# Optimization experiments

Hardware: AMD Instinct MI355X
Metric: run time of the kernel (lower is better)

The kernel has to match this reference:

```python
import jax, jax.numpy as jnp
from jax import lax
import numpy as np

D_MODEL = 1024
BATCH = 4
SEQ = 4096
DEPTH = 2
DEC_BATCH = 8
DEC_SEQ = 32

CHUNK = 64
D_A = D_MODEL
CONV_A_W = 3
D_B = D_MODEL
CONV_B_W = 4
LRU_BLOCKS = 8
LRU_BW = D_B // LRU_BLOCKS
LRU_C = 8.0
D_C = D_MODEL
C_HEADS = 8
C_HD = D_C // C_HEADS
PEER_HEADS = 8
PEER_DQ = 256
PEER_DH = PEER_DQ // 2
N_KEYS = 128
N_EXPERTS = N_KEYS * N_KEYS
PEER_TOPK = 16
PEER_BLOCK = 128
ALPHA = (2.0 * DEPTH) ** 0.25
BETA = (8.0 * DEPTH) ** -0.25
LN_EPS = 1e-5
RMS_EPS = 1e-6
IN_SPLITS = (D_A, D_A, D_A, D_B, D_B, D_C, D_C, D_C, D_C, D_MODEL, D_MODEL, D_MODEL)
IN_COLS = sum(IN_SPLITS)


def layer_norm(x, g, b):
    xf = x.astype(jnp.float32)
    mu = jnp.mean(xf, axis=-1, keepdims=True)
    var = jnp.mean(jnp.square(xf - mu), axis=-1, keepdims=True)
    return ((xf - mu) * lax.rsqrt(var + LN_EPS) * g + b).astype(x.dtype)


def causal_dwconv(u, past, w):
    width = w.shape[0]
    t_len = u.shape[1]
    full = jnp.concatenate([past.astype(u.dtype), u], axis=1)
    y = sum(full[:, k:k + t_len] * w[k] for k in range(width))
    return y, full[:, full.shape[1] - (width - 1):]


def rg_lru(x, w_a, b_a, w_x, b_x, lam, h0):
    bsz, t_len, _ = x.shape
    xf = x.astype(jnp.float32)
    xb = xf.reshape(bsz, t_len, LRU_BLOCKS, LRU_BW)
    r = jax.nn.sigmoid(jnp.einsum('btni,nij->btnj', xb, w_a).reshape(bsz, t_len, D_B) + b_a)
    gi = jax.nn.sigmoid(jnp.einsum('btni,nij->btnj', xb, w_x).reshape(bsz, t_len, D_B) + b_x)
    log_a = -LRU_C * r * jax.nn.softplus(-lam.astype(jnp.float32))
    a = jnp.exp(log_a)
    u = jnp.sqrt(-jnp.expm1(2.0 * log_a)) * (gi * xf)
    u = u.at[:, 0].add(a[:, 0] * h0.astype(jnp.float32))

    def combine(left, right):
        a1, b1 = left
        a2, b2 = right
        return a1 * a2, a2 * b1 + b2

    _, h = lax.associative_scan(combine, (a, u), axis=1)
    return h.astype(x.dtype), h[:, -1].astype(x.dtype)


def hgrn2_chunk(s0, blk):
    q, k, v, logf = blk
    l_len = q.shape[1]
    b = jnp.cumsum(logf, axis=1)
    mask = jnp.tril(jnp.ones((l_len, l_len), dtype=bool))
    diff = b[:, :, None] - b[:, None, :]
    decay = jnp.exp(jnp.where(mask[None, :, :, None, None], diff, -jnp.inf))
    att = jnp.einsum('bthd,bshd,btshd->bhts', q, k, decay)
    o = (jnp.einsum('bthd,bhde->bthe', q * jnp.exp(b), s0)
         + jnp.einsum('bhts,bshe->bthe', att, v))
    b_last = b[:, -1]
    s_new = (jnp.exp(b_last)[..., None] * s0
             + jnp.einsum('bshd,bshe->bhde', k * jnp.exp(b_last[:, None] - b), v))
    return s_new, o


def hgrn2(q, k, v, logf, s0):
    bsz, t_len, nh, _ = q.shape
    l_len = min(CHUNK, t_len)
    n_chunks = t_len // l_len

    def to_chunks(t):
        return t.reshape(bsz, n_chunks, l_len, nh, t.shape[-1]).swapaxes(0, 1)

    s_t, o = lax.scan(hgrn2_chunk, s0, (to_chunks(q), to_chunks(k), to_chunks(v), to_chunks(logf)))
    o = o.swapaxes(0, 1).reshape(bsz, t_len, nh, o.shape[-1])
    return o, s_t


def peer_block(xt, wq, keys, u_tab, v_tab):
    n = xt.shape[0]
    q = (xt @ wq).reshape(n, PEER_HEADS, 2, PEER_DH)
    s = jnp.einsum('nhpd,hpkd->nhpk', q, keys).astype(jnp.float32)
    sv, si = lax.top_k(s, PEER_TOPK)
    cand = (sv[:, :, 0, :, None] + sv[:, :, 1, None, :]).reshape(n, PEER_HEADS, PEER_TOPK * PEER_TOPK)
    cid = (si[:, :, 0, :, None] * N_KEYS + si[:, :, 1, None, :]).reshape(n, PEER_HEADS, PEER_TOPK * PEER_TOPK)
    top_s, top_p = lax.top_k(cand, PEER_TOPK)
    expert = jnp.take_along_axis(cid, top_p, axis=-1)
    g = jax.nn.softmax(top_s, axis=-1)
    h = jax.nn.gelu(jnp.einsum('nd,nhkd->nhk', xt, u_tab[expert]), approximate=False)
    return jnp.einsum('nhk,nhkd->nd', (g * h).astype(xt.dtype), v_tab[expert])


def peer(x, wq, keys, u_tab, v_tab):
    bsz, t_len, d = x.shape
    n = bsz * t_len
    blk = PEER_BLOCK if n % PEER_BLOCK == 0 else n
    xt = x.reshape(n // blk, blk, d)
    out = lax.map(lambda t: peer_block(t, wq, keys, u_tab, v_tab), xt)
    return out.reshape(bsz, t_len, d)


def trunk_layer(x, past_a, past_b, h0, s0, lb, w_in, b_in, conv_a_w, conv_b_w, conv_b_b,
                lru_wa, lru_ba, lru_wx, lru_bx, lru_lambda, hgrn_norm_g, w_out_a, w_out_b,
                w_out_c, w_o, ln1_g, ln1_b, peer_wq, peer_keys, peer_u, peer_v, ln2_g, ln2_b):
    bsz, t_len, _ = x.shape
    z = x @ w_in + b_in
    split_points = np.cumsum(IN_SPLITS)[:-1].tolist()
    a_b, a_c, a_x, b_x, b_g, c_q, c_f, c_i, c_g, g_a, g_b, g_c = jnp.split(z, split_points, axis=-1)

    conv_a, new_a = causal_dwconv(a_c * a_x, past_a, conv_a_w)
    y_a = (a_b * conv_a) @ w_out_a

    conv_b, new_b = causal_dwconv(b_x, past_b, conv_b_w)
    lru_out, h_t = rg_lru(conv_b + conv_b_b, lru_wa, lru_ba, lru_wx, lru_bx, lru_lambda, h0)
    y_b = (jax.nn.gelu(b_g, approximate=False) * lru_out) @ w_out_b

    def heads(t):
        return t.astype(jnp.float32).reshape(bsz, t_len, C_HEADS, C_HD)

    lb_h = lb.reshape(C_HEADS, C_HD)
    f = lb_h + (1.0 - lb_h) * jax.nn.sigmoid(heads(c_f))
    o, s_t = hgrn2(jax.nn.silu(heads(c_q)), 1.0 - f, heads(c_i), jnp.log(f), s0.astype(jnp.float32))
    o = o * lax.rsqrt(jnp.mean(jnp.square(o), axis=-1, keepdims=True) + RMS_EPS) * hgrn_norm_g
    o = o * jax.nn.silu(heads(c_g))
    y_c = o.reshape(bsz, t_len, D_C).astype(x.dtype) @ w_out_c

    merged = jax.nn.sigmoid(g_a) * y_a + jax.nn.sigmoid(g_b) * y_b + jax.nn.sigmoid(g_c) * y_c
    x = layer_norm(ALPHA * x + merged @ w_o, ln1_g, ln1_b)
    x = layer_norm(ALPHA * x + peer(x, peer_wq, peer_keys, peer_u, peer_v), ln2_g, ln2_b)
    return x, new_a, new_b, h_t, s_t.astype(x.dtype)


def setup_inputs(seed: int = 0) -> dict:
    key = jax.random.key(seed)
    ks = jax.random.split(key, 32)
    nrm = jax.random.normal
    f32 = jnp.float32
    a0 = jax.random.uniform(ks[15], (DEPTH, D_B), f32, 0.9, 0.999)
    a_root = a0 ** (1.0 / LRU_C)
    lru_lambda = jnp.log(a_root) - jnp.log1p(-a_root)
    return {
        'x_prompt': nrm(ks[0], (BATCH, SEQ, D_MODEL), f32),
        'x_sample': nrm(ks[1], (DEC_BATCH, DEC_SEQ, D_MODEL), f32),
        'state_conv_a': nrm(ks[2], (DEPTH, DEC_BATCH, CONV_A_W - 1, D_A), f32),
        'state_conv_b': nrm(ks[3], (DEPTH, DEC_BATCH, CONV_B_W - 1, D_B), f32),
        'state_lru': 0.5 * nrm(ks[4], (DEPTH, DEC_BATCH, D_B), f32),
        'state_hgrn': 0.5 * nrm(ks[5], (DEPTH, DEC_BATCH, C_HEADS, C_HD, C_HD), f32),
        'w_in': nrm(ks[6], (DEPTH, D_MODEL, IN_COLS), f32) * D_MODEL ** -0.5,
        'b_in': 0.02 * nrm(ks[7], (DEPTH, IN_COLS), f32),
        'conv_a_w': nrm(ks[8], (DEPTH, CONV_A_W, D_A), f32) * CONV_A_W ** -0.5,
        'conv_b_w': nrm(ks[9], (DEPTH, CONV_B_W, D_B), f32) * CONV_B_W ** -0.5,
        'conv_b_b': 0.02 * nrm(ks[10], (DEPTH, D_B), f32),
        'lru_wa': nrm(ks[11], (DEPTH, LRU_BLOCKS, LRU_BW, LRU_BW), f32) * LRU_BW ** -0.5,
        'lru_ba': 0.02 * nrm(ks[12], (DEPTH, D_B), f32),
        'lru_wx': nrm(ks[13], (DEPTH, LRU_BLOCKS, LRU_BW, LRU_BW), f32) * LRU_BW ** -0.5,
        'lru_bx': 0.02 * nrm(ks[14], (DEPTH, D_B), f32),
        'lru_lambda': lru_lambda,
        'hgrn_lb_logits': 0.5 * nrm(ks[16], (DEPTH, D_C), f32),
        'hgrn_norm_g': 1.0 + 0.05 * nrm(ks[17], (DEPTH, C_HD), f32),
        'w_out_a': nrm(ks[18], (DEPTH, D_A, D_MODEL), f32) * D_A ** -0.5,
        'w_out_b': nrm(ks[19], (DEPTH, D_B, D_MODEL), f32) * D_B ** -0.5,
        'w_out_c': nrm(ks[20], (DEPTH, D_C, D_MODEL), f32) * D_C ** -0.5,
        'w_o': nrm(ks[21], (DEPTH, D_MODEL, D_MODEL), f32) * (BETA * D_MODEL ** -0.5),
        'ln1_g': 1.0 + 0.05 * nrm(ks[22], (DEPTH, D_MODEL), f32),
        'ln1_b': 0.02 * nrm(ks[23], (DEPTH, D_MODEL), f32),
        'peer_wq': nrm(ks[24], (DEPTH, D_MODEL, PEER_HEADS * PEER_DQ), f32) * D_MODEL ** -0.5,
        'peer_keys': nrm(ks[25], (DEPTH, PEER_HEADS, 2, N_KEYS, PEER_DH), f32) * PEER_DH ** -0.5,
        'peer_u': nrm(ks[26], (DEPTH, N_EXPERTS, D_MODEL), f32) * D_MODEL ** -0.5,
        'peer_v': nrm(ks[27], (DEPTH, N_EXPERTS, D_MODEL), f32) * (BETA * PEER_HEADS ** -0.5),
        'ln2_g': 1.0 + 0.05 * nrm(ks[28], (DEPTH, D_MODEL), f32),
        'ln2_b': 0.02 * nrm(ks[29], (DEPTH, D_MODEL), f32),
    }


def reference(x_prompt, x_sample, state_conv_a, state_conv_b, state_lru, state_hgrn,
              w_in, b_in, conv_a_w, conv_b_w, conv_b_b, lru_wa, lru_ba, lru_wx, lru_bx,
              lru_lambda, hgrn_lb_logits, hgrn_norm_g, w_out_a, w_out_b, w_out_c, w_o,
              ln1_g, ln1_b, peer_wq, peer_keys, peer_u, peer_v, ln2_g, ln2_b):
    p = jax.nn.softmax(hgrn_lb_logits.astype(jnp.float32), axis=0)
    lbs = jnp.cumsum(p, axis=0) - p[0]
    xp, xs = x_prompt, x_sample
    bp = xp.shape[0]
    pa_l, pb_l, ph_l, ps_l = [], [], [], []
    sa_l, sb_l, sh_l, ss_l = [], [], [], []
    for l in range(DEPTH):
        lp = (w_in[l], b_in[l], conv_a_w[l], conv_b_w[l], conv_b_b[l], lru_wa[l], lru_ba[l],
              lru_wx[l], lru_bx[l], lru_lambda[l], hgrn_norm_g[l], w_out_a[l], w_out_b[l],
              w_out_c[l], w_o[l], ln1_g[l], ln1_b[l], peer_wq[l], peer_keys[l], peer_u[l],
              peer_v[l], ln2_g[l], ln2_b[l])
        xp, pa, pb, ph, ps = trunk_layer(
            xp,
            jnp.zeros((bp, CONV_A_W - 1, D_A), xp.dtype),
            jnp.zeros((bp, CONV_B_W - 1, D_B), xp.dtype),
            jnp.zeros((bp, D_B), xp.dtype),
            jnp.zeros((bp, C_HEADS, C_HD, C_HD), xp.dtype),
            lbs[l], *lp)
        xs, sa, sb, sh, ss = trunk_layer(
            xs, state_conv_a[l], state_conv_b[l], state_lru[l], state_hgrn[l], lbs[l], *lp)
        pa_l.append(pa); pb_l.append(pb); ph_l.append(ph); ps_l.append(ps)
        sa_l.append(sa); sb_l.append(sb); sh_l.append(sh); ss_l.append(ss)
    return (xp, xs,
            jnp.stack(pa_l), jnp.stack(pb_l), jnp.stack(ph_l), jnp.stack(ps_l),
            jnp.stack(sa_l), jnp.stack(sb_l), jnp.stack(sh_l), jnp.stack(ss_l))
```

## Files before the change

kernel.hip:

```cpp
#include <hip/hip_runtime.h>
#include <hip/hip_bf16.h>
#include <hip/hip_cooperative_groups.h>
#include <cstdio>
namespace cg = cooperative_groups;

typedef unsigned short bfu;
using bf16x8 = __attribute__((ext_vector_type(8))) short;
using f32x4 = __attribute__((ext_vector_type(4))) float;
#define DEVI __device__ __forceinline__

constexpr float ALPHA = 1.41421356237f;
constexpr int NCOL = 12288;

constexpr size_t O_WIN = 0;
constexpr size_t O_WOA = O_WIN + 25165824;
constexpr size_t O_WOB = O_WOA + 2097152;
constexpr size_t O_WOC = O_WOB + 2097152;
constexpr size_t O_WO = O_WOC + 2097152;
constexpr size_t O_WQ = O_WO + 2097152;
constexpr size_t O_KEYS = O_WQ + 4194304;
constexpr size_t O_LRU = O_KEYS + 524288;
constexpr size_t O_UTB = O_LRU + 524288;
constexpr size_t O_VTB = O_UTB + 33554432;
constexpr size_t O_LBS = O_VTB + 33554432;
// ... 201 lines not shown
    for (int i = 0; i < 4; ++i) {
      int r = ty + i * 16;
      float4 v = *reinterpret_cast<const float4*>(src + (long)(r0 + r) * C + c0 + tx * 4);
      float* tp = tile + r * 65 + tx * 4;
      tp[0] = v.x; tp[1] = v.y; tp[2] = v.z; tp[3] = v.w;
    }
  }
  __syncthreads();
  {
    int c = tid >> 2, rs = (tid & 3) * 16;
    unsigned pk[8];
#pragma unroll
    for (int i = 0; i < 8; ++i) {
      unsigned lo = f2b(tile[(rs + 2 * i) * 65 + c]);
      unsigned hi = f2b(tile[(rs + 2 * i + 1) * 65 + c]);
      pk[i] = lo | (hi << 16);
    }
    uint4* dp = reinterpret_cast<uint4*>(dst + (long)(c0 + c) * R + r0 + rs);
    dp[0] = make_uint4(pk[0], pk[1], pk[2], pk[3]);
    dp[1] = make_uint4(pk[4], pk[5], pk[6], pk[7]);
  }
}
DEVI void convert_chunk(const float* __restrict__ src, bfu* __restrict__ dst, int tid) {
  int o = tid * 8;
  float4 a = *reinterpret_cast<const float4*>(src + o);
  float4 b = *reinterpret_cast<const float4*>(src + o + 4);
  uint4 r;
  r.x = f2b(a.x) | ((unsigned)f2b(a.y) << 16);
  r.y = f2b(a.z) | ((unsigned)f2b(a.w) << 16);
  r.z = f2b(b.x) | ((unsigned)f2b(b.y) << 16);
  r.w = f2b(b.z) | ((unsigned)f2b(b.w) << 16);
  *reinterpret_cast<uint4*>(dst + o) = r;
}

typedef float f32x2 __attribute__((ext_vector_type(2)));
constexpr float U_SCALE = 64.f, V_SCALE = 8.f;
DEVI void convert_chunk_fp8(const float* __restrict__ src, unsigned char* __restrict__ dst, float scale, int tid) {
  int o = tid * 16;
  uint4 r;
  unsigned rr[4];
#pragma unroll
  for (int q = 0; q < 4; ++q) {
    float4 a = *reinterpret_cast<const float4*>(src + o + q * 4);
    int p = __builtin_amdgcn_cvt_pk_fp8_f32(a.x * scale, a.y * scale, 0, false);
    p = __builtin_amdgcn_cvt_pk_fp8_f32(a.z * scale, a.w * scale, p, true);
    rr[q] = (unsigned)p;
  }
  r = make_uint4(rr[0], rr[1], rr[2], rr[3]);
  *reinterpret_cast<uint4*>(dst + o) = r;
}

DEVI void phase_prep(const Params& P, int l, char* smem) {
  const int tid = ltid();
  char* ws = P.ws;
  float* tile = reinterpret_cast<float*>(smem);
  const int NT_WIN = 3072, NT_SQ = 256, NT_WQ = 512, NT_LRU = 64;
  const int T0 = NT_WIN, T1 = T0 + 4 * NT_SQ, T2 = T1 + NT_WQ, T3 = T2 + NT_LRU;
  const int C0 = T3 + 128, C1 = C0 + 4096, C2 = C1 + 4096;
  const int X0 = C2;
  const int L0 = X0 + (l == 0 ? 8 : 0);
  for (int id = blockIdx.x; id < L0; id += gridDim.x) {
    if (id < T0) {
      int tr = id / 192, tc = id % 192;
      transpose_tile(P.in[6] + (long)l * 1024 * 12288, (bfu*)(ws + O_WIN), 1024, 12288, tr * 64, tc * 64, tile, tid);
    } else if (id < T1) {
      int q = id - T0, w = q >> 8, t = q & 255;
      const float* src = P.in[18 + w] + (long)l * 1048576;
      bfu* dst = (bfu*)(ws + (w == 0 ? O_WOA : w == 1 ? O_WOB : w == 2 ? O_WOC : O_WO));
      transpose_tile(src, dst, 1024, 1024, (t >> 4) * 64, (t & 15) * 64, tile, tid);
    } else if (id < T2) {
      int q = id - T1;
      transpose_tile(P.in[24] + (long)l * 2097152, (bfu*)(ws + O_WQ), 1024, 2048, (q >> 5) * 64, (q & 31) * 64, tile, tid);
    } else if (id < T3) {
      int q = id - T2, mtx = q >> 2, t = q & 3, g = mtx >> 3, nb = mtx & 7;
      const float* src = P.in[g == 0 ? 11 : 13] + (long)l * 131072 + nb * 16384;
      transpose_tile(src, (bfu*)(ws + O_LRU) + mtx * 16384, 128, 128, (t >> 1) * 64, (t & 1) * 64, tile, tid);
    } else if (id < C0) {
      int q = id - T3;
      convert_chunk(P.in[25] + (long)l * 262144 + (long)q * 2048, (bfu*)(ws + O_KEYS) + (long)q * 2048, tid);
    } else if (id < C1) {
      int q = id - C0;
      convert_chunk_fp8(P.in[26] + (long)l * 16777216 + (long)q * 4096, (unsigned char*)(ws + O_UTB) + (long)q * 4096, U_SCALE, tid);
    } else if (id < C2) {
      int q = id - C1;
      convert_chunk_fp8(P.in[27] + (long)l * 16777216 + (long)q * 4096, (unsigned char*)(ws + O_VTB) + (long)q * 4096, V_SCALE, tid);
    } else {
      int q = id - X0;
      int c = (q & 3) * 256 + tid, ll = q >> 2;
      float a0 = P.in[16][c], a1 = P.in[16][1024 + c];
      float mx = fmaxf(a0, a1);
      float e0 = __expf(a0 - mx), e1 = __expf(a1 - mx);
      float p1 = e1 / (e0 + e1);
      float* lbs = (float*)(ws + O_LBS);
      lbs[ll * 1024 + c] = (ll == 0) ? 0.f : p1;
    }
  }
}

DEVI void phase_xcopy(const Params& P) {
  const int tid = ltid();
  bfu* xb = (bfu*)(P.ws + O_XB);
  for (int it = blockIdx.x; it < 16640; it += gridDim.x) {
    TokInfo ti = tokinfo(it);
    const float* src = ti.sample ? P.in[1] + (long)(ti.seq * 32 + ti.t) * 1024 : P.in[0] + (long)(ti.seq * 4096 + ti.t) * 1024;
    float* dst = xrow(P, it);
    int c = tid * 4;
    float4 v = *reinterpret_cast<const float4*>(src + c);
    *reinterpret_cast<float4*>(dst + c) = v;
    uint2 r;
    r.x = f2b(v.x) | ((unsigned)f2b(v.y) << 16);
    r.y = f2b(v.z) | ((unsigned)f2b(v.w) << 16);
    *reinterpret_cast<uint2*>(xb + (long)it * 1024 + c) = r;
  }
}

DEVI void phase_inproj(const Params& P, int l, int pass, char* smem) {
  const int tid = ltid();
  const int ntok = pass ? 8192 : 8448, base = pass ? 8448 : 0;
  const int nM = ntok / 128, nN = 96;
  const bfu* xb = (const bfu*)wsp(P, O_XB) + (long)base * 1024;
  const bfu* wT = (const bfu*)wsp(P, O_WIN);
  bfu* z = (bfu*)wsp(P, O_Z);
  const float* bin = P.in[7] + l * NCOL;
  for (int id = blockIdx.x; id < nM * nN; id += gridDim.x) {
    int pm, pn; tile_rc(id, nM, nN, pm, pn);
    f32x4 acc[4][4]; ZERO_ACC(acc);
    gemm_core(acc, xb + (long)pm * 128 * 1024, 1024, wT + (long)pn * 128 * 1024, 1024, 1024, smem, tid);
    epi_store_bf16(acc, bin + pn * 128, z + (long)pm * 128 * NCOL + pn * 128, NCOL, smem, tid);
  }
}

DEVI void load4bf(const bfu* p, float (&o)[4]) {
  uint2 v = *reinterpret_cast<const uint2*>(p);
  o[0] = __uint_as_float(v.x << 16); o[1] = __uint_as_float(v.x & 0xFFFF0000u);
  o[2] = __uint_as_float(v.y << 16); o[3] = __uint_as_float(v.y & 0xFFFF0000u);
}
DEVI void store4bf(bfu* p, const float (&v)[4]) {
  uint2 r;
  r.x = f2b(v[0]) | ((unsigned)f2b(v[1]) << 16);
  r.y = f2b(v[2]) | ((unsigned)f2b(v[3]) << 16);
  *reinterpret_cast<uint2*>(p) = r;
}
DEVI void ld4f(const float* p, float (&o)[4]) {
  float4 v = *reinterpret_cast<const float4*>(p);
  o[0] = v.x; o[1] = v.y; o[2] = v.z; o[3] = v.w;
}
DEVI void mixab_row4(const Params& P, int l, int base, int lt0, int tid) {
  const int it0 = base + lt0;
  const TokInfo ti = tokinfo(it0);
  const int T = ti.sample ? 32 : 4096;
  const int t0 = ti.t;
  const bfu* z = (const bfu*)(P.ws + O_Z);
  const int c = tid * 4;
  {
// ... 165 lines not shown
      bfu* bp = US + ((2 * w + mi) * 16 + fq * 4) * 128 + fr;
#pragma unroll
      for (int n = 0; n < 8; ++n)
#pragma unroll
        for (int j = 0; j < 4; ++j) bp[j * 128 + n * 16] = f2b(acc[mi][n][j]);
    }
  } else {
    long sb = ((long)((l * 8 + ci.seqi) * 8 + h)) << 14;
    const float* S0 = P.in[5] + sb;
    float* So = P.out + OUT_HGS + sb;
#pragma unroll
    for (int mi = 0; mi < 2; ++mi)
#pragma unroll
      for (int n = 0; n < 8; ++n) {
        __builtin_amdgcn_sched_barrier(0);
        int e0 = (2 * w + mi) * 16 + fq * 4, dd = n * 16 + fr;
        float4 s0 = *reinterpret_cast<const float4*>(S0 + dd * 128 + e0);
        float dcl = decl[dd];
        float4 r;
        r.x = dcl * s0.x + acc[mi][n][0]; r.y = dcl * s0.y + acc[mi][n][1];
        r.z = dcl * s0.z + acc[mi][n][2]; r.w = dcl * s0.w + acc[mi][n][3];
        *reinterpret_cast<float4*>(So + dd * 128 + e0) = r;
      }
  }
}

DEVI void phase2(const Params& P, int l, int pass, char* smem) {
  const int tid = ltid();
  const int ntok = pass ? 8192 : 8448, base = pass ? 8448 : 0;
  const int nck = pass ? 128 : 136;
  const int nH = nck * 8;
  const int total = nH + ntok / 4;
  for (int id = blockIdx.x; id < total; id += gridDim.x) {
    if (id < nH) h1_item(P, l, id >> 3, id & 7, smem, tid);
    else mixab_row4(P, l, base, (id - nH) * 4, tid);
  }
}

DEVI void gate_tile(const Params& P, int l, int pm, int q, char* smem, int tid) {
  const int nb = q >> 1, hb = q & 1;
  const bfu* cb = (const bfu*)(P.ws + O_CB);
  const bfu* A = cb + (long)pm * 128 * 1024 + nb * 128;
  const bfu* Wa = (const bfu*)(P.ws + O_LRU) + nb * 16384 + hb * 64 * 128;
  const bfu* Wx = Wa + 8 * 16384;
  float* au0 = (float*)(P.ws + O_AU);
  float* au1 = au0 + (long)8448 * 1024;
  const float* ba = P.in[12] + l * 1024;
  const float* bx = P.in[14] + l * 1024;
  const float* lam = P.in[15] + l * 1024;
  f32x4 acc[4][4]; ZERO_ACC(acc);
  gemm_core_t<1>(acc, A, 1024, Wa, 128, 128, smem, tid, Wx);
  epi_stage_f32(acc, smem, tid);
  const float* T = reinterpret_cast<const float*>(smem);
#pragma unroll 4
  for (int q = 0; q < 8; ++q) {
    const int id = tid + 256 * q, row = id >> 4, g4 = id & 15;
    const int cl = g4 * 4, wcc = cl >> 5, c32 = cl & 31;
    const long grow = (long)pm * 128 + row;
    const int col = nb * 128 + hb * 64 + cl;
    float4 rp = *reinterpret_cast<const float4*>(T + row * 128 + wcc * 64 + c32);
    float4 gp = *reinterpret_cast<const float4*>(T + row * 128 + wcc * 64 + 32 + c32);
    float xv[4], bav[4], bxv[4], lmv[4];
    load4bf(cb + grow * 1024 + col, xv);
    ld4f(ba + col, bav); ld4f(bx + col, bxv); ld4f(lam + col, lmv);
    const float rpa[4] = {rp.x, rp.y, rp.z, rp.w}, gpa[4] = {gp.x, gp.y, gp.z, gp.w};
    float av[4], uv[4];
#pragma unroll
    for (int i = 0; i < 4; ++i) {
      float r = sigmoidf_(rpa[i] + bav[i]);
      float gi = sigmoidf_(gpa[i] + bxv[i]);
      float a = __expf(-8.f * log1pf(__expf(-lmv[i])) * r);
      av[i] = a;
      uv[i] = sqrtf(fmaxf(1.f - a * a, 0.f)) * gi * xv[i];
    }
    *reinterpret_cast<float4*>(au0 + grow * 1024 + col) = make_float4(av[0], av[1], av[2], av[3]);
    *reinterpret_cast<float4*>(au1 + grow * 1024 + col) = make_float4(uv[0], uv[1], uv[2], uv[3]);
  }
}
DEVI void h2_item(const Params& P, int l, int pass, int item, int tid) {
  const int sh = item >> 6, blk = item & 63;
  const int idx = blk * 256 + tid, e = idx >> 7, d = idx & 127;
  bfu* US = (bfu*)(P.ws + O_US) + ((long)sh * 64 << 14) + idx;
  const float* dec = (const float*)(P.ws + O_DEC) + (long)sh * 64 * 128 + d;
  float S = 0.f;
  for (int c0 = 0; c0 < 64; c0 += 8) {
    float u[8], dc[8];
#pragma unroll
    for (int i = 0; i < 8; ++i) { u[i] = b2f(US[(long)(c0 + i) << 14]); dc[i] = dec[(c0 + i) * 128]; }
#pragma unroll
    for (int i = 0; i < 8; ++i) { US[(long)(c0 + i) << 14] = f2b(S); S = dc[i] * S + u[i]; }
  }
  const int sl = sh >> 3, h = sh & 7, b = pass * 2 + sl;
  P.out[OUT_HGP + (((long)((l * 4 + b) * 8 + h)) << 14) + d * 128 + e] = S;
}
DEVI void phase3(const Params& P, int l, int pass, char* smem) {
  const int tid = ltid();
  const int ntok = pass ? 8192 : 8448;
  const int nG = (ntok / 128) * 16, nH2 = 1024;
  for (int id = blockIdx.x; id < nG + nH2; id += gridDim.x) {
    if (id < nG) gate_tile(P, l, id >> 4, id & 15, smem, tid);
    else h2_item(P, l, pass, id - nG, tid);
  }
}

DEVI void lsum_item(const Params& P, int tile, int cg4, int tid) {
  const int w = tid >> 6, lane = tid & 63;
  const int ch = (cg4 * 4 + w) * 64 + lane;
  const float* a0 = (const float*)(P.ws + O_AU) + (long)tile * 128 * 1024 + ch;
  const float* u0 = a0 + (long)8448 * 1024;
  float A = 1.f, H = 0.f;
  for (int r0 = 0; r0 < 128; r0 += 16) {
    float av[16], uv[16];
#pragma unroll
    for (int i = 0; i < 16; ++i) { av[i] = a0[(long)(r0 + i) * 1024]; uv[i] = u0[(long)(r0 + i) * 1024]; }
#pragma unroll
    for (int i = 0; i < 16; ++i) { H = av[i] * H + uv[i]; A *= av[i]; }
  }
  float* ls = (float*)(P.ws + O_LSUM) + (long)tile * 2048;
  ls[ch] = A; ls[1024 + ch] = H;
}

DEVI void h3_item(const Params& P, int l, int ck, int h, char* smem, int tid) {
  const ChunkInfo ci = chunkinfo(ck);
  const int lane = tid & 63, w = tid >> 6, fr = lane & 15, fq = lane >> 4;
  bfu* QT = (bfu*)smem;
  bfu* KT = QT + 64 * 136;
  bfu* AT = KT + 64 * 136;
  bfu* BS = AT + 64 * 72;
  float* bmid = (float*)(BS + 128 * 72);
  const int d = tid & 127, hf = tid >> 7, L = ci.L, Lh = L >> 1;
  const float lb = ((const float*)(P.ws + O_LBS))[l * 1024 + h * 128 + d];
  const bfu* Z = (const bfu*)(P.ws + O_Z);
  const bfu* zqb = Z + (long)ci.lt0 * NCOL + 5 * 1024 + h * 128;
  __syncthreads();
  {
    uint4 vq[4], vf[4], vi[4];
#pragma unroll
    for (int q = 0; q < 4; ++q) {
      const int idx = tid + 256 * q;
      const int sr = (idx & 15) | (((idx >> 8) & 3) << 4), c16 = ((idx >> 4) & 3) | (((idx >> 6) & 3) << 2);
      if (sr < L) {
        const bfu* rp = zqb + (long)sr * NCOL + c16 * 8;
        vq[q] = *reinterpret_cast<const uint4*>(rp);
        vf[q] = *reinterpret_cast<const uint4*>(rp + 1024);
        vi[q] = *reinterpret_cast<const uint4*>(rp + 2048);
      } else { vq[q] = make_uint4(0, 0, 0, 0); vf[q] = vq[q]; vi[q] = vq[q]; }
    }
#pragma unroll
    for (int q = 0; q < 4; ++q) {
      const int idx = tid + 256 * q;
      const int sr = (idx & 15) | (((idx >> 8) & 3) << 4), c16 = ((idx >> 4) & 3) | (((idx >> 6) & 3) << 2);
      *reinterpret_cast<uint4*>(QT + sr * 136 + c16 * 8) = vq[q];
      *reinterpret_cast<uint4*>(KT + sr * 136 + c16 * 8) = vf[q];
      const unsigned vv[4] = {vi[q].x, vi[q].y, vi[q].z, vi[q].w};
#pragma unroll
      for (int i = 0; i < 4; ++i) {
        BS[(c16 * 8 + 2 * i) * 72 + sr] = (bfu)(vv[i] & 0xFFFFu);
        BS[(c16 * 8 + 2 * i + 1) * 72 + sr] = (bfu)(vv[i] >> 16);
      }
    }
  }
  __syncthreads();
  if (hf == 0) {
    float rel = 0.f;
#pragma unroll 8
    for (int t = Lh - 1; t >= 0; --t) {
      float f = lb + (1.f - lb) * sigmoidf_(b2f(KT[t * 136 + d]));
      float q = siluf_(b2f(QT[t * 136 + d]));
      QT[t * 136 + d] = f2b(q * __expf(fminf(rel, 80.f)));
      KT[t * 136 + d] = f2b((1.f - f) * __expf(-rel));
      rel -= __logf(f);
// ... 70 lines not shown
      int e2 = tid >> 1, dd0 = (tid & 1) * 32;
#pragma unroll
      for (int q4 = 0; q4 < 4; ++q4) {
        uint4 v = *reinterpret_cast<const uint4*>(src + e2 * 128 + sl * 64 + dd0 + q4 * 8);
        const float* bm = bmid + sl * 64 + dd0 + q4 * 8;
        unsigned vv[4] = {v.x, v.y, v.z, v.w};
        unsigned rr[4];
#pragma unroll
        for (int i = 0; i < 4; ++i) {
          float lo = __uint_as_float(vv[i] << 16) * __expf(bm[2 * i]);
          float hi = __uint_as_float(vv[i] & 0xFFFF0000u) * __expf(bm[2 * i + 1]);
          rr[i] = f2b(lo) | ((unsigned)f2b(hi) << 16);
        }
        *reinterpret_cast<uint4*>(BS + e2 * 72 + dd0 + q4 * 8) = make_uint4(rr[0], rr[1], rr[2], rr[3]);
      }
    } else {
      const float* S0 = P.in[5] + (((long)((l * 8 + ci.seqi) * 8 + h)) << 14);
#pragma unroll 4
      for (int dd = hf * 32; dd < hf * 32 + 32; ++dd)
        BS[d * 72 + dd] = f2b(S0[(sl * 64 + dd) * 128 + d] * __expf(bmid[sl * 64 + dd]));
    }
    __syncthreads();
#pragma unroll
    for (int kk = 0; kk < 2; ++kk) {
#pragma unroll
      for (int n = 0; n < 8; ++n) {
        bf16x8 b = *reinterpret_cast<const bf16x8*>(BS + (n * 16 + fr) * 72 + kk * 32 + fq * 8);
        o[n] = __builtin_amdgcn_mfma_f32_16x16x32_bf16(aq[sl * 2 + kk], b, o[n], 0, 0, 0);
      }
    }
  }
  float rinv[4];
#pragma unroll
  for (int j = 0; j < 4; ++j) {
    float ss = 0.f;
#pragma unroll
    for (int n = 0; n < 8; ++n) ss += o[n][j] * o[n][j];
    ss += __shfl_xor(ss, 1); ss += __shfl_xor(ss, 2); ss += __shfl_xor(ss, 4); ss += __shfl_xor(ss, 8);
    rinv[j] = rsqrtf(ss * (1.f / 128.f) + 1e-6f);
  }
  const float* ng = P.in[17] + l * 128;
  bfu* UC = (bfu*)(P.ws + O_UC);
#pragma unroll
  for (int n = 0; n < 8; ++n)
#pragma unroll
    for (int j = 0; j < 4; ++j) {
      int t = 16 * w + fq * 4 + j, e = n * 16 + fr;
      if (t < L) {
        float g = b2f(QT[t * 136 + e]);
        UC[(long)(ci.lt0 + t) * 1024 + h * 128 + e] = f2b(o[n][j] * rinv[j] * ng[e] * siluf_(g));
      }
    }
}
DEVI void phase4(const Params& P, int l, int pass, char* smem) {
  const int tid = ltid();
  const int nck = pass ? 128 : 136;
  const int nH = nck * 8;
  const int nL = 64 * 4;
  for (int id = blockIdx.x; id < nH + nL; id += gridDim.x) {
    if (id < nH) h3_item(P, l, id >> 3, id & 7, smem, tid);
    else { int q = id - nH; lsum_item(P, q >> 2, q & 3, tid); }
  }
}

DEVI void phase5(const Params& P, int l, int pass) {
  const int tid = ltid();
  const int ntok = pass ? 8192 : 8448, base = pass ? 8448 : 0;
  const int nItems = (ntok / 128) * 4;
  const int w = tid >> 6, lane = tid & 63;
  const float* AU0 = (const float*)(P.ws + O_AU);
  const float* AU1 = AU0 + (long)8448 * 1024;
  const float* LS = (const float*)(P.ws + O_LSUM);
  const bfu* Z = (const bfu*)(P.ws + O_Z);
  bfu* UB = (bfu*)(P.ws + O_UB);
  for (int id = blockIdx.x; id < nItems; id += gridDim.x) {
    const int tile = id >> 2, ch = ((id & 3) * 4 + w) * 64 + lane;
    const int lt0 = tile * 128;
    const TokInfo t0 = tokinfo(base + lt0);
    float hcur = 0.f;
    if (!t0.sample) {
      int jf = tile - (t0.t >> 7);
#pragma unroll 4
      for (int i = jf; i < tile; ++i) hcur = LS[(long)i * 2048 + ch] * hcur + LS[(long)i * 2048 + 1024 + ch];
    }
    for (int r0 = 0; r0 < 128; r0 += 8) {
      float av[8], uv[8], gv[8];
#pragma unroll
      for (int i = 0; i < 8; ++i) {
        long row = lt0 + r0 + i;
        av[i] = AU0[row * 1024 + ch]; uv[i] = AU1[row * 1024 + ch];
        gv[i] = b2f(Z[row * NCOL + 4 * 1024 + ch]);
      }
#pragma unroll
      for (int i = 0; i < 8; ++i) {
        int r = r0 + i;
        if (t0.sample && (r & 31) == 0) hcur = P.in[4][(long)(l * 8 + t0.seq + (r >> 5)) * 1024 + ch];
        hcur = av[i] * hcur + uv[i];
        UB[(long)(lt0 + r) * 1024 + ch] = f2b(geluf_(gv[i]) * hcur);
        if (t0.sample && (r & 31) == 31) P.out[OUT_LRS + (long)(l * 8 + t0.seq + (r >> 5)) * 1024 + ch] = hcur;
      }
    }
    if (!t0.sample && t0.t + 128 == 4096) P.out[OUT_LRP + (long)(l * 4 + t0.seq) * 1024 + ch] = hcur;
  }
}

template <int BR>
DEVI void p6_branch(const Params& P, int pm, int pn, float* macc, char* smem, int tid) {
  asm volatile("" : "+s"(pm), "+s"(pn));
  const bfu* Z = (const bfu*)(P.ws + O_Z);
  bfu* M = (bfu*)(P.ws + O_CB);
  const bfu* A = (const bfu*)(P.ws + (BR == 0 ? O_UA : BR == 1 ? O_UB : O_UC)) + (long)pm * 128 * 1024;
  const bfu* B = (const bfu*)(P.ws + (BR == 0 ? O_WOA : BR == 1 ? O_WOB : O_WOC)) + (long)pn * 128 * 1024;
  f32x4 acc[4][4]; ZERO_ACC(acc);
  gemm_core(acc, A, 1024, B, 1024, 1024, smem, tid);
  epi_stage_f32(acc, smem, tid);
  const float* T = reinterpret_cast<const float*>(smem);
#pragma unroll 8
  for (int q = 0; q < 16; ++q) {
    const int id = tid + 256 * q, row = id >> 5, c4 = id & 31;
    const long grow = (long)pm * 128 + row;
    const int gcol = pn * 128 + c4 * 4;
    float4 a = *reinterpret_cast<const float4*>(T + row * 128 + c4 * 4);
    float g[4];
    load4bf(Z + grow * NCOL + (9 + BR) * 1024 + gcol, g);
    float v[4] = {sigmoidf_(g[0]) * a.x, sigmoidf_(g[1]) * a.y, sigmoidf_(g[2]) * a.z, sigmoidf_(g[3]) * a.w};
    if (BR > 0) {
      float4 mo = *reinterpret_cast<const float4*>(macc + grow * 1024 + gcol);
      v[0] += mo.x; v[1] += mo.y; v[2] += mo.z; v[3] += mo.w;
    }
    if (BR < 2) *reinterpret_cast<float4*>(macc + grow * 1024 + gcol) = make_float4(v[0], v[1], v[2], v[3]);
    else store4bf(M + grow * 1024 + gcol, v);
  }
}
DEVI void phase6(const Params& P, int l, int pass, char* smem) {
  const int tid = ltid();
  const int ntok = pass ? 8192 : 8448;
  const int nM = ntok / 128, nN = 8;
  const bfu* Z = (const bfu*)(P.ws + O_Z);
  bfu* M = (bfu*)(P.ws + O_CB);
  for (int id = blockIdx.x; id < nM * nN; id += gridDim.x) {
    int pm, pn; tile_rc_m(id, nM, nN, pm, pn);
    float* macc = (float*)(P.ws + O_AU);
    p6_branch<0>(P, pm, pn, macc, smem, tid);
    p6_branch<1>(P, pm, pn, macc, smem, tid);
    p6_branch<2>(P, pm, pn, macc, smem, tid);
  }
}

DEVI void phase7(const Params& P, int l, int pass, char* smem) {
  const int tid = ltid();
  const int ntok = pass ? 8192 : 8448, base = pass ? 8448 : 0;
  const int nM = ntok / 128, nN = 8;
  const bfu* M = (const bfu*)wsp(P, O_CB);
  const bfu* W = (const bfu*)wsp(P, O_WO);
  float* pre = (float*)wsp(P, O_PRE);
// ... 12 lines not shown
        float4 xx = *reinterpret_cast<const float4*>(xrow(P, base + grow) + gcol);
        *reinterpret_cast<float4*>(pre + (long)grow * 1024 + gcol) =
            make_float4(ALPHA * xx.x + a.x, ALPHA * xx.y + a.y, ALPHA * xx.z + a.z, ALPHA * xx.w + a.w);
      }
    }
  }
}

DEVI void phase8(const Params& P, int l, int pass) {
  const int tid = ltid();
  const int ntok = pass ? 8192 : 8448, base = pass ? 8448 : 0;
  const int w = tid >> 6, lane = tid & 63;
  const float* pre = (const float*)wsp(P, O_PRE);
  const float* g = P.in[22] + l * 1024;
  const float* b = P.in[23] + l * 1024;
  bfu* xb = (bfu*)wsp(P, O_XB);
  for (int id = blockIdx.x; id < ntok / 4; id += gridDim.x) {
    int lt = id * 4 + w, it = base + lt;
    const float* src = pre + (long)lt * 1024;
    float v[16];
#pragma unroll
    for (int q = 0; q < 4; ++q) {
      float4 t = *reinterpret_cast<const float4*>(src + q * 256 + lane * 4);
      v[q * 4] = t.x; v[q * 4 + 1] = t.y; v[q * 4 + 2] = t.z; v[q * 4 + 3] = t.w;
    }
    float s = 0.f;
#pragma unroll
    for (int i = 0; i < 16; ++i) s += v[i];
    float mu = wave_sum(s) * (1.f / 1024.f);
    float ss = 0.f;
#pragma unroll
    for (int i = 0; i < 16; ++i) { float dlt = v[i] - mu; ss += dlt * dlt; }
    float rs = rsqrtf(wave_sum(ss) * (1.f / 1024.f) + 1e-5f);
    float* xr = xrow(P, it);
#pragma unroll
    for (int q = 0; q < 4; ++q) {
      int c = q * 256 + lane * 4;
      float o[4];
#pragma unroll
      for (int i = 0; i < 4; ++i) o[i] = (v[q * 4 + i] - mu) * rs * g[c + i] + b[c + i];
      *reinterpret_cast<float4*>(xr + c) = make_float4(o[0], o[1], o[2], o[3]);
      store4bf(xb + (long)it * 1024 + c, o);
    }
  }
}

DEVI void phase9(const Params& P, int l, int pass, char* smem) {
  const int tid = ltid();
  const int ntok = pass ? 8192 : 8448, base = pass ? 8448 : 0;
  const int nM = ntok / 128, nN = 16;
  const bfu* xb = (const bfu*)wsp(P, O_XB) + (long)base * 1024;
  const bfu* W = (const bfu*)wsp(P, O_WQ);
  bfu* qp = (bfu*)wsp(P, O_QP);
  for (int id = blockIdx.x; id < nM * nN; id += gridDim.x) {
    int pm, pn; tile_rc_m(id, nM, nN, pm, pn);
    f32x4 acc[4][4]; ZERO_ACC(acc);
    gemm_core(acc, xb + (long)pm * 128 * 1024, 1024, W + (long)pn * 128 * 1024, 1024, 1024, smem, tid);
    epi_store_bf16(acc, nullptr, qp + (long)pm * 128 * 2048 + pn * 128, 2048, smem, tid);
  }
}
DEVI void phase10(const Params& P, int l, int pass, char* smem) {
  const int tid = ltid();
  const int ntok = pass ? 8192 : 8448;
  const int nM = ntok / 128, nN = 16;
  const bfu* qp = (const bfu*)wsp(P, O_QP);
  const bfu* KB = (const bfu*)wsp(P, O_KEYS);
  float* sc = (float*)wsp(P, O_SC);
  for (int id = blockIdx.x; id < nM * nN; id += gridDim.x) {
    int pm = id >> 4, pn = id & 15;
    f32x4 acc[4][4]; ZERO_ACC(acc);
    gemm_core(acc, qp + (long)pm * 128 * 2048 + pn * 128, 2048, KB + (long)pn * 16384, 128, 128, smem, tid);
    epi_stage_f32(acc, smem, tid);
    {
      const float* T = reinterpret_cast<const float*>(smem);
#pragma unroll 8
      for (int q = 0; q < 16; ++q) {
        const int id = tid + 256 * q, row = id >> 5, c4 = id & 31;
        *reinterpret_cast<float4*>(sc + (long)(pm * 128 + row) * 2048 + pn * 128 + c4 * 4) =
            *reinterpret_cast<const float4*>(T + row * 128 + c4 * 4);
      }
    }
  }
}

constexpr int KLOW = 12;
__constant__ unsigned char CAND_IJ[50] = {
  0x00,0x01,0x02,0x03,0x04,0x05,0x06,0x07,0x08,0x09,0x0A,0x0B,0x0C,0x0D,0x0E,0x0F,
  0x10,0x11,0x12,0x13,0x14,0x15,0x16,0x17,
  0x20,0x21,0x22,0x23,0x24,
  0x30,0x31,0x32,0x33,
  0x40,0x41,0x42,
  0x50,0x51, 0x60,0x61, 0x70,0x71,
  0x80,0x90,0xA0,0xB0,0xC0,0xD0,0xE0,0xF0};
DEVI unsigned fkey(float f) {
  unsigned u = __float_as_uint(f);
  return (u & 0x80000000u) ? ~u : (u | 0x80000000u);
}
DEVI void dec16(uint4 v, f32x2 (&o)[8]) {
  o[0] = __builtin_amdgcn_cvt_pk_f32_fp8((int)v.x, false); o[1] = __builtin_amdgcn_cvt_pk_f32_fp8((int)v.x, true);
  o[2] = __builtin_amdgcn_cvt_pk_f32_fp8((int)v.y, false); o[3] = __builtin_amdgcn_cvt_pk_f32_fp8((int)v.y, true);
  o[4] = __builtin_amdgcn_cvt_pk_f32_fp8((int)v.z, false); o[5] = __builtin_amdgcn_cvt_pk_f32_fp8((int)v.z, true);
  o[6] = __builtin_amdgcn_cvt_pk_f32_fp8((int)v.w, false); o[7] = __builtin_amdgcn_cvt_pk_f32_fp8((int)v.w, true);
}
DEVI void phase11(const Params& P, int l, int pass, char* smem) {
  const int ntok = pass ? 8192 : 8448, base = pass ? 8448 : 0;
  const int tid = ltid(); const int w = tid >> 6, lane = tid & 63;
  float* scl = (float*)smem;
  float* sv = scl + 2048;
  int* si = (int*)(sv + 256);
  float* tops = (float*)(si + 256);
  int* tope = (int*)(tops + 128);
  float* wgt = (float*)(tope + 128);
  float* svs = wgt + 128;
  int* sis = (int*)(svs + 256);
  float* red = (float*)(sis + 256);
  float* stat = red + 4096;
  const float* SC = (const float*)(P.ws + O_SC);
  const unsigned char* UT = (const unsigned char*)(P.ws + O_UTB);
  const unsigned char* VTb = (const unsigned char*)(P.ws + O_VTB);
  const float* g2 = P.in[28] + l * 1024;
  const float* b2 = P.in[29] + l * 1024;
  bfu* xb = (bfu*)(P.ws + O_XB);
  const unsigned long long ltmask = (1ull << lane) - 1ull;
  for (int lt = blockIdx.x; lt < ntok; lt += gridDim.x) {
    const int it = base + lt;
    float* xr = xrow(P, it);
    __syncthreads();
    {
      const float4* s4 = reinterpret_cast<const float4*>(SC + (long)lt * 2048);
      reinterpret_cast<float4*>(scl)[tid] = s4[tid];
// ... 231 lines not shown
  nloc = mine > 0u ? mine : 1u; nx = cnt > 0u ? cnt : 1u;
}
DEVI void xcd_barrier(unsigned* bar, unsigned x, unsigned nloc, unsigned nx) {
  asm volatile("s_waitcnt vmcnt(0)" ::: "memory");
  __syncthreads();
  if (threadIdx.x == 0) {
    __builtin_amdgcn_s_waitcnt(0);
    const unsigned old = xb_add(&bar[XB_XSUB(x)], 1u);
    const unsigned gen = old / nloc;
    if (old + 1u == (gen + 1u) * nloc) {
      __builtin_amdgcn_fence(__ATOMIC_RELEASE, "agent");
      asm volatile("s_waitcnt vmcnt(0)" ::: "memory");
      const unsigned og = xb_add(&bar[XB_TOP], 1u);
      const unsigned tg = og / nx;
      if (og + 1u == (tg + 1u) * nx) xb_add(&bar[XB_TOPGEN], 1u);
      else XB_SPIN(xb_ld(&bar[XB_TOPGEN]) == tg, bar);
      __builtin_amdgcn_fence(__ATOMIC_ACQUIRE, "agent");
      xb_add(&bar[XB_XGEN(x)], 1u);
      asm volatile("s_waitcnt vmcnt(0)" ::: "memory");
    } else {
      XB_SPIN(xb_ld(&bar[XB_XGEN(x)]) == gen, bar);
      __builtin_amdgcn_fence(__ATOMIC_ACQUIRE, "agent");
      asm volatile("s_waitcnt vmcnt(0)" ::: "memory");
    }
  }
  __syncthreads();
}

__global__ void __launch_bounds__(256, 2) fwd_megakernel(Params P) {
  __shared__ __attribute__((aligned(16))) char smem[65536];
  cg::grid_group grid = cg::this_grid();
  unsigned* bar = (unsigned*)(P.ws + O_BAR);
  const unsigned xcc = xb_xcc_id();
  if (threadIdx.x == 0) (void)xb_add(&bar[XB_XCNT(xcc)], 1u);
  unsigned nloc = 1u, nx = 1u;
#define LND asm volatile("" : "+s"(l), "+s"(pass))
#define GSYNC xcd_barrier(bar, xcc, nloc, nx)
#pragma unroll 1
  for (int l = 0; l < 2; ++l) {
    phase_prep(P, l, smem);
    if (l == 0) {
      phase_xcopy(P);
      grid.sync();
      if (threadIdx.x == 0) xcd_census(bar, xcc, nloc, nx);
    } else {
      GSYNC;
    }
#pragma unroll 1
    for (int pass = 0; pass < 2; ++pass) {
      LND; phase_inproj(P, l, pass, smem); GSYNC;
      LND; phase2(P, l, pass, smem); GSYNC;
      LND; phase3(P, l, pass, smem); GSYNC;
      LND; phase4(P, l, pass, smem); GSYNC;
      LND; phase5(P, l, pass); GSYNC;
      LND; phase6(P, l, pass, smem); GSYNC;
      LND; phase7(P, l, pass, smem); GSYNC;
      LND; phase8(P, l, pass); GSYNC;
      LND; phase9(P, l, pass, smem); GSYNC;
      LND; phase10(P, l, pass, smem); GSYNC;
      LND; phase11(P, l, pass, smem); if (!(l == 1 && pass == 1)) GSYNC;
    }
  }
}

extern "C" void kernel_launch(void* const* d_in, const int* in_sizes, int n_in, void* d_out, int out_size,
                              void* d_ws, size_t ws_size, hipStream_t stream) {
  static int grid_blocks = 0;
  if (!grid_blocks) {
    int dev = 0, cus = 0, per_cu = 0;
    hipGetDevice(&dev);
    hipDeviceGetAttribute(&cus, hipDeviceAttributeMultiprocessorCount, dev);
    hipOccupancyMaxActiveBlocksPerMultiprocessor(&per_cu, fwd_megakernel, 256, 0);
    if (per_cu > 2) per_cu = 2;
    if (per_cu < 1) per_cu = 1;
    grid_blocks = cus * per_cu;
  }
  if (ws_size < O_END) fprintf(stderr, "workspace too small: %zu < %zu\n", ws_size, (size_t)O_END);
  hipMemsetAsync((char*)d_ws + O_BAR, 0, 16384, stream);
  Params p{};
  for (int i = 0; i < 30; ++i) p.in[i] = (const float*)d_in[i];
  p.out = (float*)d_out;
  p.ws = (char*)d_ws;
  void* args[] = {&p};
  hipError_t e = hipLaunchCooperativeKernel((void*)fwd_megakernel, dim3(grid_blocks), dim3(256), args, 0, stream);
  if (e != hipSuccess) fprintf(stderr, "cooperative launch failed: %s (grid %d)\n", hipGetErrorString(e), grid_blocks);
}
```

Before: 4.910 ms.

## Fuse LRU chunk-summary into gate tiles and merge PEER query/score phases

Each gate tile now computes the RG-LRU chunk summaries (decay product and partial state) from its LDS tile right after writing a/u, so the separate lsum pass is removed. The apply scan moves into phase4 next to h3 items, which drops one grid barrier. Phase9 and phase10 are merged: each block writes its query tile and then, after a workgroup fence and barrier, immediately computes the key scores for the same tile, which drops another grid barrier. In exchange, gate tiles do a serial 128-row scan on 64 threads, and the merged tiles depend on memory visibility within a block.

```diff
diff --git a/kernel.hip b/kernel.hip
--- a/kernel.hip
+++ b/kernel.hip
@@ -277,7 +277,7 @@
 
 DEVI void phase_prep(const Params& P, int l, char* smem) {
   const int tid = ltid();
-  char* ws = P.ws;
+  char* ws = wsp(P, 0);
   float* tile = reinterpret_cast<float*>(smem);
   const int NT_WIN = 3072, NT_SQ = 256, NT_WQ = 512, NT_LRU = 64;
   const int T0 = NT_WIN, T1 = T0 + 4 * NT_SQ, T2 = T1 + NT_WQ, T3 = T2 + NT_LRU;
@@ -324,7 +324,7 @@
 
 DEVI void phase_xcopy(const Params& P) {
   const int tid = ltid();
-  bfu* xb = (bfu*)(P.ws + O_XB);
+  bfu* xb = (bfu*)wsp(P, O_XB);
   for (int it = blockIdx.x; it < 16640; it += gridDim.x) {
     TokInfo ti = tokinfo(it);
     const float* src = ti.sample ? P.in[1] + (long)(ti.seq * 32 + ti.t) * 1024 : P.in[0] + (long)(ti.seq * 4096 + ti.t) * 1024;
@@ -596,6 +596,7 @@
   gemm_core_t<1>(acc, A, 1024, Wa, 128, 128, smem, tid, Wx);
   epi_stage_f32(acc, smem, tid);
   const float* T = reinterpret_cast<const float*>(smem);
+  float* Tw = reinterpret_cast<float*>(smem);
 #pragma unroll 4
   for (int q = 0; q < 8; ++q) {
     const int id = tid + 256 * q, row = id >> 4, g4 = id & 15;
@@ -619,13 +620,31 @@
     }
     *reinterpret_cast<float4*>(au0 + grow * 1024 + col) = make_float4(av[0], av[1], av[2], av[3]);
     *reinterpret_cast<float4*>(au1 + grow * 1024 + col) = make_float4(uv[0], uv[1], uv[2], uv[3]);
+    *reinterpret_cast<float4*>(Tw + row * 128 + wcc * 64 + c32) = make_float4(av[0], av[1], av[2], av[3]);
+    *reinterpret_cast<float4*>(Tw + row * 128 + wcc * 64 + 32 + c32) = make_float4(uv[0], uv[1], uv[2], uv[3]);
+  }
+  __syncthreads();
+  if (tid < 64) {
+    const int wcc = tid >> 5, c32 = tid & 31;
+    const float* ta = T + wcc * 64 + c32;
+    float Ap = 1.f, Hp = 0.f;
+#pragma unroll 1
+    for (int r0 = 0; r0 < 128; r0 += 16) {
+      float av[16], uv[16];
+#pragma unroll
+      for (int i = 0; i < 16; ++i) { av[i] = ta[(r0 + i) * 128]; uv[i] = ta[(r0 + i) * 128 + 32]; }
+#pragma unroll
+      for (int i = 0; i < 16; ++i) { Hp = av[i] * Hp + uv[i]; Ap *= av[i]; }
+    }
+    float* ls = (float*)(P.ws + O_LSUM) + (long)pm * 2048 + nb * 128 + hb * 64 + tid;
+    ls[0] = Ap; ls[1024] = Hp;
   }
 }
 DEVI void h2_item(const Params& P, int l, int pass, int item, int tid) {
   const int sh = item >> 6, blk = item & 63;
   const int idx = blk * 256 + tid, e = idx >> 7, d = idx & 127;
-  bfu* US = (bfu*)(P.ws + O_US) + ((long)sh * 64 << 14) + idx;
-  const float* dec = (const float*)(P.ws + O_DEC) + (long)sh * 64 * 128 + d;
+  bfu* US = (bfu*)wsp(P, O_US) + ((long)sh * 64 << 14) + idx;
+  const float* dec = (const float*)wsp(P, O_DEC) + (long)sh * 64 * 128 + d;
   float S = 0.f;
   for (int c0 = 0; c0 < 64; c0 += 8) {
     float u[8], dc[8];
@@ -650,7 +669,7 @@
 DEVI void lsum_item(const Params& P, int tile, int cg4, int tid) {
   const int w = tid >> 6, lane = tid & 63;
   const int ch = (cg4 * 4 + w) * 64 + lane;
-  const float* a0 = (const float*)(P.ws + O_AU) + (long)tile * 128 * 1024 + ch;
+  const float* a0 = (const float*)wsp(P, O_AU) + (long)tile * 128 * 1024 + ch;
   const float* u0 = a0 + (long)8448 * 1024;
   float A = 1.f, H = 0.f;
   for (int r0 = 0; r0 < 128; r0 += 16) {
@@ -660,7 +679,7 @@
 #pragma unroll
     for (int i = 0; i < 16; ++i) { H = av[i] * H + uv[i]; A *= av[i]; }
   }
-  float* ls = (float*)(P.ws + O_LSUM) + (long)tile * 2048;
+  float* ls = (float*)wsp(P, O_LSUM) + (long)tile * 2048;
   ls[ch] = A; ls[1024 + ch] = H;
 }
 
@@ -837,55 +856,51 @@
       }
     }
 }
+DEVI void apply_item(const Params& P, int l, int pass, int id, int tid) {
+  const int base = pass ? 8448 : 0;
+  const int w = tid >> 6, lane = tid & 63;
+  const float* AU0 = (const float*)wsp(P, O_AU);
+  const float* AU1 = AU0 + (long)8448 * 1024;
+  const float* LS = (const float*)wsp(P, O_LSUM);
+  const bfu* Z = (const bfu*)wsp(P, O_Z);
+  bfu* UB = (bfu*)wsp(P, O_UB);
+  const int tile = id >> 2, ch = ((id & 3) * 4 + w) * 64 + lane;
+  const int lt0 = tile * 128;
+  const TokInfo t0 = tokinfo(base + lt0);
+  float hcur = 0.f;
+  if (!t0.sample) {
+    int jf = tile - (t0.t >> 7);
+#pragma unroll 4
+    for (int i = jf; i < tile; ++i) hcur = LS[(long)i * 2048 + ch] * hcur + LS[(long)i * 2048 + 1024 + ch];
+  }
+  for (int r0 = 0; r0 < 128; r0 += 8) {
+    float av[8], uv[8], gv[8];
+#pragma unroll
+    for (int i = 0; i < 8; ++i) {
+      long row = lt0 + r0 + i;
+      av[i] = AU0[row * 1024 + ch]; uv[i] = AU1[row * 1024 + ch];
+      gv[i] = b2f(Z[row * NCOL + 4 * 1024 + ch]);
+    }
+#pragma unroll
+    for (int i = 0; i < 8; ++i) {
+      int r = r0 + i;
+      if (t0.sample && (r & 31) == 0) hcur = P.in[4][(long)(l * 8 + t0.seq + (r >> 5)) * 1024 + ch];
+      hcur = av[i] * hcur + uv[i];
+      UB[(long)(lt0 + r) * 1024 + ch] = f2b(geluf_(gv[i]) * hcur);
+      if (t0.sample && (r & 31) == 31) P.out[OUT_LRS + (long)(l * 8 + t0.seq + (r >> 5)) * 1024 + ch] = hcur;
+    }
+  }
+  if (!t0.sample && t0.t + 128 == 4096) P.out[OUT_LRP + (long)(l * 4 + t0.seq) * 1024 + ch] = hcur;
+}
 DEVI void phase4(const Params& P, int l, int pass, char* smem) {
   const int tid = ltid();
+  const int ntok = pass ? 8192 : 8448;
   const int nck = pass ? 128 : 136;
   const int nH = nck * 8;
-  const int nL = 64 * 4;
-  for (int id = blockIdx.x; id < nH + nL; id += gridDim.x) {
-    if (id < nH) h3_item(P, l, id >> 3, id & 7, smem, tid);
-    else { int q = id - nH; lsum_item(P, q >> 2, q & 3, tid); }
-  }
-}
-
-DEVI void phase5(const Params& P, int l, int pass) {
-  const int tid = ltid();
-  const int ntok = pass ? 8192 : 8448, base = pass ? 8448 : 0;
-  const int nItems = (ntok / 128) * 4;
-  const int w = tid >> 6, lane = tid & 63;
-  const float* AU0 = (const float*)(P.ws + O_AU);
-  const float* AU1 = AU0 + (long)8448 * 1024;
-  const float* LS = (const float*)(P.ws + O_LSUM);
-  const bfu* Z = (const bfu*)(P.ws + O_Z);
-  bfu* UB = (bfu*)(P.ws + O_UB);
-  for (int id = blockIdx.x; id < nItems; id += gridDim.x) {
-    const int tile = id >> 2, ch = ((id & 3) * 4 + w) * 64 + lane;
-    const int lt0 = tile * 128;
-    const TokInfo t0 = tokinfo(base + lt0);
-    float hcur = 0.f;
-    if (!t0.sample) {
-      int jf = tile - (t0.t >> 7);
-#pragma unroll 4
-      for (int i = jf; i < tile; ++i) hcur = LS[(long)i * 2048 + ch] * hcur + LS[(long)i * 2048 + 1024 + ch];
-    }
-    for (int r0 = 0; r0 < 128; r0 += 8) {
-      float av[8], uv[8], gv[8];
-#pragma unroll
-      for (int i = 0; i < 8; ++i) {
-        long row = lt0 + r0 + i;
-        av[i] = AU0[row * 1024 + ch]; uv[i] = AU1[row * 1024 + ch];
-        gv[i] = b2f(Z[row * NCOL + 4 * 1024 + ch]);
-      }
-#pragma unroll
-      for (int i = 0; i < 8; ++i) {
-        int r = r0 + i;
-        if (t0.sample && (r & 31) == 0) hcur = P.in[4][(long)(l * 8 + t0.seq + (r >> 5)) * 1024 + ch];
-        hcur = av[i] * hcur + uv[i];
-        UB[(long)(lt0 + r) * 1024 + ch] = f2b(geluf_(gv[i]) * hcur);
-        if (t0.sample && (r & 31) == 31) P.out[OUT_LRS + (long)(l * 8 + t0.seq + (r >> 5)) * 1024 + ch] = hcur;
-      }
-    }
-    if (!t0.sample && t0.t + 128 == 4096) P.out[OUT_LRP + (long)(l * 4 + t0.seq) * 1024 + ch] = hcur;
+  const int nA = (ntok / 128) * 4;
+  for (int id = blockIdx.x; id < nA + nH; id += gridDim.x) {
+    if (id < nA) apply_item(P, l, pass, id, tid);
+    else { int q = id - nA; h3_item(P, l, q >> 3, q & 7, smem, tid); }
   }
 }
 
@@ -1004,30 +1019,28 @@
   const bfu* xb = (const bfu*)wsp(P, O_XB) + (long)base * 1024;
   const bfu* W = (const bfu*)wsp(P, O_WQ);
   bfu* qp = (bfu*)wsp(P, O_QP);
-  for (int id = blockIdx.x; id < nM * nN; id += gridDim.x) {
-    int pm, pn; tile_rc_m(id, nM, nN, pm, pn);
-    f32x4 acc[4][4]; ZERO_ACC(acc);
-    gemm_core(acc, xb + (long)pm * 128 * 1024, 1024, W + (long)pn * 128 * 1024, 1024, 1024, smem, tid);
-    epi_store_bf16(acc, nullptr, qp + (long)pm * 128 * 2048 + pn * 128, 2048, smem, tid);
-  }
-}
-DEVI void phase10(const Params& P, int l, int pass, char* smem) {
-  const int tid = ltid();
-  const int ntok = pass ? 8192 : 8448;
-  const int nM = ntok / 128, nN = 16;
-  const bfu* qp = (const bfu*)wsp(P, O_QP);
   const bfu* KB = (const bfu*)wsp(P, O_KEYS);
   float* sc = (float*)wsp(P, O_SC);
   for (int id = blockIdx.x; id < nM * nN; id += gridDim.x) {
-    int pm = id >> 4, pn = id & 15;
-    f32x4 acc[4][4]; ZERO_ACC(acc);
-    gemm_core(acc, qp + (long)pm * 128 * 2048 + pn * 128, 2048, KB + (long)pn * 16384, 128, 128, smem, tid);
-    epi_stage_f32(acc, smem, tid);
+    int pm, pn; tile_rc_m(id, nM, nN, pm, pn);
     {
+      f32x4 acc[4][4]; ZERO_ACC(acc);
+      gemm_core(acc, xb + (long)pm * 128 * 1024, 1024, W + (long)pn * 128 * 1024, 1024, 1024, smem, tid);
+      epi_store_bf16(acc, nullptr, qp + (long)pm * 128 * 2048 + pn * 128, 2048, smem, tid);
+    }
+    asm volatile("s_waitcnt vmcnt(0)" ::: "memory");
+    __builtin_amdgcn_fence(__ATOMIC_RELEASE, "workgroup");
+    __syncthreads();
+    __builtin_amdgcn_fence(__ATOMIC_ACQUIRE, "workgroup");
+    asm volatile("" : "+s"(pm), "+s"(pn));
+    {
+      f32x4 acc[4][4]; ZERO_ACC(acc);
+      gemm_core(acc, qp + (long)pm * 128 * 2048 + pn * 128, 2048, KB + (long)pn * 16384, 128, 128, smem, tid);
+      epi_stage_f32(acc, smem, tid);
       const float* T = reinterpret_cast<const float*>(smem);
 #pragma unroll 8
       for (int q = 0; q < 16; ++q) {
-        const int id = tid + 256 * q, row = id >> 5, c4 = id & 31;
+        const int id2 = tid + 256 * q, row = id2 >> 5, c4 = id2 & 31;
         *reinterpret_cast<float4*>(sc + (long)(pm * 128 + row) * 2048 + pn * 128 + c4 * 4) =
             *reinterpret_cast<const float4*>(T + row * 128 + c4 * 4);
       }
@@ -1365,12 +1378,10 @@
       LND; phase2(P, l, pass, smem); GSYNC;
       LND; phase3(P, l, pass, smem); GSYNC;
       LND; phase4(P, l, pass, smem); GSYNC;
-      LND; phase5(P, l, pass); GSYNC;
       LND; phase6(P, l, pass, smem); GSYNC;
       LND; phase7(P, l, pass, smem); GSYNC;
       LND; phase8(P, l, pass); GSYNC;
       LND; phase9(P, l, pass, smem); GSYNC;
-      LND; phase10(P, l, pass, smem); GSYNC;
       LND; phase11(P, l, pass, smem); if (!(l == 1 && pass == 1)) GSYNC;
     }
   }
```

Result: no change. 4.819 ms (-1.8%).
